# Optimization experiments

Measured on AMD Instinct MI355X. Metric: run time of the kernel, lower is better.

Reference implementation:

```python
"""Hybrid decoder layer: parallel stick-breaking attention and forgetting attention (FoX)
branches merged by per-channel sigmoid gates (Griffin-style), followed by a gated MLP
with a causal depthwise convolution (ConvFFN). 16 learned meta tokens are prepended
before the first layer and dropped from the output.

Inputs:  x (BATCH, SEQ, D_MODEL) float32 plus learned parameters.
Output:  (BATCH, SEQ, D_MODEL).
"""
import math
import jax, jax.numpy as jnp
from jax import lax
import numpy as np

D_MODEL = 1024
BATCH = 32
SEQ = 2048
DEPTH = 1

N_META = 16
BLOCK_Q = 128
HEAD_DIM = 64
H_SB = 8
H_FOX = 8
W_SB = H_SB * HEAD_DIM
W_FOX = H_FOX * HEAD_DIM
D_FF = ((8 * D_MODEL // 3 + 127) // 128) * 128
CONV_W = 3
RMS_EPS = 1e-6
IN_SIZES = (W_SB, W_SB, W_SB, W_FOX, W_FOX, W_FOX, H_FOX, D_MODEL, D_MODEL)
IN_COLS = 3 * W_SB + 3 * W_FOX + H_FOX + 2 * D_MODEL


def rmsnorm(x, g):
    xf = x.astype(jnp.float32)
    r = lax.rsqrt(jnp.mean(xf * xf, axis=-1, keepdims=True) + RMS_EPS)
    return (xf * r).astype(x.dtype) * g


def split_heads(t, n_heads):
    b, l, _ = t.shape
    return t.reshape(b, l, n_heads, HEAD_DIM).transpose(0, 2, 1, 3)


def merge_heads(t):
    b, h, l, d = t.shape
    return t.transpose(0, 2, 1, 3).reshape(b, l, h * d)


def query_blocks(total_len):
    bounds = [(0, min(N_META, total_len))]
    for s in range(N_META, total_len, BLOCK_Q):
        bounds.append((s, min(s + BLOCK_Q, total_len)))
    return bounds


def stick_breaking_block(q, k, v, start):
    tq, tk = q.shape[2], k.shape[2]
    z = jnp.einsum('bhqd,bhkd->bhqk', q, k).astype(jnp.float32) / math.sqrt(HEAD_DIM)
    t_idx = start + jnp.arange(tq)[:, None]
    s_idx = jnp.arange(tk)[None, :]
    strict = s_idx < t_idx
    log_beta = jax.nn.log_sigmoid(z)
    log_keep = jnp.where(strict, jax.nn.log_sigmoid(-z), 0.0)
    after = lax.cumsum(log_keep, axis=3, reverse=True) - log_keep
    w = jnp.where(strict, jnp.exp(log_beta + after), 0.0)
    return jnp.einsum('bhqk,bhkd->bhqd', w.astype(v.dtype), v)


def forgetting_block(q, k, v, cum_log_f, start):
    tq, tk = q.shape[2], k.shape[2]
    z = jnp.einsum('bhqd,bhkd->bhqk', q, k).astype(jnp.float32) / math.sqrt(HEAD_DIM)
    z = z + cum_log_f[:, :, start:start + tq, None] - cum_log_f[:, :, None, :tk]
    t_idx = start + jnp.arange(tq)[:, None]
    s_idx = jnp.arange(tk)[None, :]
    z = jnp.where(s_idx <= t_idx, z, -jnp.inf)
    p = jax.nn.softmax(z, axis=-1)
    return jnp.einsum('bhqk,bhkd->bhqd', p.astype(v.dtype), v)


def hybrid_mixer(h, w_in, b_forget, w_branch_sb, w_branch_fox, w_out):
    total_len = h.shape[1]
    proj = h @ w_in
    split_at = np.cumsum(IN_SIZES)[:-1].tolist()
    q_sb, k_sb, v_sb, q_fx, k_fx, v_fx, f_logit, g_sb, g_fx = jnp.split(proj, split_at, axis=-1)
    q_sb, k_sb, v_sb = split_heads(q_sb, H_SB), split_heads(k_sb, H_SB), split_heads(v_sb, H_SB)
    q_fx, k_fx, v_fx = split_heads(q_fx, H_FOX), split_heads(k_fx, H_FOX), split_heads(v_fx, H_FOX)
    log_f = jax.nn.log_sigmoid(f_logit.astype(jnp.float32) + b_forget.astype(jnp.float32))
    cum_log_f = jnp.cumsum(log_f, axis=1).transpose(0, 2, 1)

    out_sb, out_fx = [], []
    for start, end in query_blocks(total_len):
        out_sb.append(stick_breaking_block(q_sb[:, :, start:end], k_sb[:, :, :end], v_sb[:, :, :end], start))
        out_fx.append(forgetting_block(q_fx[:, :, start:end], k_fx[:, :, :end], v_fx[:, :, :end], cum_log_f, start))
    o_sb = merge_heads(jnp.concatenate(out_sb, axis=2))
    o_fx = merge_heads(jnp.concatenate(out_fx, axis=2))

    merged = jax.nn.sigmoid(g_sb) * (o_sb @ w_branch_sb) + jax.nn.sigmoid(g_fx) * (o_fx @ w_branch_fox)
    return merged @ w_out


def conv_ffn(h, w_up, conv_w, w_down):
    total_len = h.shape[1]
    u = h @ w_up
    u_pad = jnp.pad(u, ((0, 0), (CONV_W - 1, 0), (0, 0)))
    uc = sum(conv_w[j] * u_pad[:, j:j + total_len] for j in range(CONV_W))
    a, b = jnp.split(uc, 2, axis=-1)
    return (jax.nn.silu(a) * b) @ w_down


def setup_inputs(seed: int = 0) -> dict:
    key = jax.random.key(seed)
    ks = jax.random.split(key, 14)
    f32 = jnp.float32
    x = jax.random.normal(ks[0], (BATCH, SEQ, D_MODEL), f32)
    meta_tokens = jax.random.normal(ks[1], (N_META, D_MODEL), f32)
    norm_mix_g = 1.0 + 0.02 * jax.random.normal(ks[2], (DEPTH, D_MODEL), f32)
    w_in = jax.random.normal(ks[3], (DEPTH, D_MODEL, IN_COLS), f32) * D_MODEL ** -0.5
    b_forget = jnp.linspace(1.0, 6.0, H_FOX, dtype=f32)[None, :] + 0.1 * jax.random.normal(ks[4], (DEPTH, H_FOX), f32)
    w_branch_sb = jax.random.normal(ks[5], (DEPTH, W_SB, D_MODEL), f32) * W_SB ** -0.5
    w_branch_fox = jax.random.normal(ks[6], (DEPTH, W_FOX, D_MODEL), f32) * W_FOX ** -0.5
    w_out = jax.random.normal(ks[7], (DEPTH, D_MODEL, D_MODEL), f32) * D_MODEL ** -0.5
    norm_ffn_g = 1.0 + 0.02 * jax.random.normal(ks[8], (DEPTH, D_MODEL), f32)
    w_up = jax.random.normal(ks[9], (DEPTH, D_MODEL, 2 * D_FF), f32) * D_MODEL ** -0.5
    conv_w = jax.random.normal(ks[10], (DEPTH, CONV_W, 2 * D_FF), f32) * CONV_W ** -0.5
    w_down = jax.random.normal(ks[11], (DEPTH, D_FF, D_MODEL), f32) * D_FF ** -0.5
    norm_final_g = 1.0 + 0.02 * jax.random.normal(ks[12], (D_MODEL,), f32)
    return {"x": x, "meta_tokens": meta_tokens, "norm_mix_g": norm_mix_g, "w_in": w_in,
            "b_forget": b_forget, "w_branch_sb": w_branch_sb, "w_branch_fox": w_branch_fox,
            "w_out": w_out, "norm_ffn_g": norm_ffn_g, "w_up": w_up, "conv_w": conv_w,
            "w_down": w_down, "norm_final_g": norm_final_g}


def reference(x, meta_tokens, norm_mix_g, w_in, b_forget, w_branch_sb, w_branch_fox,
              w_out, norm_ffn_g, w_up, conv_w, w_down, norm_final_g):
    b = x.shape[0]
    meta = jnp.broadcast_to(meta_tokens[None].astype(x.dtype), (b, N_META, D_MODEL))
    h = jnp.concatenate([meta, x], axis=1)
    for layer in range(DEPTH):
        h = h + hybrid_mixer(rmsnorm(h, norm_mix_g[layer]), w_in[layer], b_forget[layer],
                             w_branch_sb[layer], w_branch_fox[layer], w_out[layer])
        h = h + conv_ffn(rmsnorm(h, norm_ffn_g[layer]), w_up[layer], conv_w[layer], w_down[layer])
    return rmsnorm(h, norm_final_g)[:, N_META:]
```

## Files before the change

### kernel.hip

```cpp
#include <hip/hip_runtime.h>
#include <hip/hip_cooperative_groups.h>
#include <cstdio>
#include <cstdint>
namespace cg = cooperative_groups;

#define LAS __attribute__((address_space(3)))
typedef unsigned short bf16_t;
typedef short bf16x8 __attribute__((ext_vector_type(8)));
typedef short s16x4 __attribute__((ext_vector_type(4)));
typedef float f32x2 __attribute__((ext_vector_type(2)));
typedef float f32x4 __attribute__((ext_vector_type(4)));
typedef float f32x16 __attribute__((ext_vector_type(16)));
typedef unsigned u32x2 __attribute__((ext_vector_type(2)));
typedef unsigned u32x4 __attribute__((ext_vector_type(4)));
typedef __bf16 bf16x2_t __attribute__((ext_vector_type(2)));

constexpr int NB = 32, SEQ = 2048, NMETA = 16, L = SEQ + NMETA, D = 1024, M = NB * L, DFF = 2816;
constexpr int NQKV = 3072, NGATE = 2048, NIN = 5120, INCOLS = 5128, NUP = 2 * DFF;
constexpr float EPS = 1e-6f, LOG2E = 1.4426950408889634f, C2 = 0.125f * LOG2E;
static_assert(M % 256 == 0, "M tiles");

constexpr size_t MiB = 1u << 20;
constexpr size_t WS_BAR = 800 * 1024, WS_BAR_BYTES = 16384;
constexpr size_t WS_SS1 = 0, WS_SS2 = 512 * 1024, WS_FL = 1 * MiB, WS_CUM = 4 * MiB, WS_METAH = 7 * MiB;
// ... 89 lines not shown
            PG8_LDA(At, 0, 1); PG8_STAGE(PG8_SB(0, 0), b2, voffB); PG8_STAGE(PG8_SB(0, 1), b2 + hstB, voffB); PG8_STAGE(PG8_SA(0, 0), a2, voffA);
            PG8_WAIT_V(8); PG8_WAIT_L(0); PG8_BAR; PG8_MMA(1, 0, At, B0); PG8_MMA(1, 1, At, B1); PG8_BAR; PG8_SCHED;
            PG8_LDB(B0, 1, 0); PG8_LDB(B1, 1, 1); PG8_SCHED; PG8_LDA(At, 1, 0); PG8_STAGE(PG8_SA(0, 1), a2 + hstA, voffA);
            PG8_WAIT_V(8); PG8_WAIT_L(0); PG8_BAR; PG8_MMA(0, 0, At, B0); PG8_MMA(0, 1, At, B1); PG8_BAR; PG8_SCHED;
            PG8_LDA(At, 1, 1); PG8_STAGE(PG8_SB(1, 0), b3, voffB); PG8_STAGE(PG8_SB(1, 1), b3 + hstB, voffB); PG8_STAGE(PG8_SA(1, 0), a3, voffA);
            PG8_WAIT_V(8); PG8_WAIT_L(0); PG8_BAR; PG8_MMA(1, 0, At, B0); PG8_MMA(1, 1, At, B1); PG8_BAR; PG8_SCHED;
        }
        if (wr == 0) PG8_BAR;
        E(acc, cur, wr, wc, fr, fq);
        if (!has_next) break;
#pragma unroll
        for (int a = 0; a < 2; ++a)
#pragma unroll
            for (int b = 0; b < 2; ++b)
#pragma unroll
                for (int m = 0; m < 4; ++m)
#pragma unroll
                    for (int n = 0; n < 2; ++n) acc[a][b][m][n] = (f32x4){0.f, 0.f, 0.f, 0.f};
        cur = nxt; cA = nA; cB = nB; ++ui;
        if (wr == 1) PG8_BAR;
    }
    PG8_WAIT_V(0);
    PG8_BAR;
#undef PG8_SA
#undef PG8_SB
#undef PG8_STAGE
#undef PG8_LDA
#undef PG8_LDB
#undef PG8_MMA
}

typedef f32x4 Acc[2][2][4][2];
struct EpiIn {
    bf16_t* QKV; bf16_t* G;
    __device__ __forceinline__ void operator()(const Acc& acc, const Unit& u, int wr, int wc, int fr, int fq) const {
        const int row0 = u.pm * BM + wr * 64 + fr; const bool gate = u.pn >= 12;
        bf16_t* base; int ldc; float sc = 1.f;
        if (!gate) { base = QKV + u.pn * 256; ldc = NQKV; if (u.pn == 0 || u.pn == 1 || u.pn == 6 || u.pn == 7) sc = C2; } else { base = G + (u.pn - 12) * 256; ldc = NGATE; }
        const int col0 = wc * 32 + 8 * fq;
#pragma unroll
        for (int ai = 0; ai < 2; ++ai)
#pragma unroll
            for (int m = 0; m < 4; ++m) { bf16_t* rowp = base + (size_t)(row0 + ai * HALF + m * 16) * ldc + col0;
#pragma unroll
                for (int bj = 0; bj < 2; ++bj) { f32x4 v0 = acc[ai][bj][m][0], v1 = acc[ai][bj][m][1];
                    if (gate) {
#pragma unroll
                        for (int j = 0; j < 4; ++j) { v0[j] = sigmoid_(v0[j]); v1[j] = sigmoid_(v1[j]); } }
                    else { v0 = v0 * sc; v1 = v1 * sc; }
                    u32x4 w; w.x = cvtpk(v0[0], v0[1]); w.y = cvtpk(v0[2], v0[3]); w.z = cvtpk(v1[0], v1[1]); w.w = cvtpk(v1[2], v1[3]);
                    *(u32x4*)(rowp + bj * HALF) = w; } }
    }
};
template <int PASS> struct EpiBr {
    const bf16_t* G; bf16_t* MG;
    __device__ __forceinline__ void operator()(const Acc& acc, const Unit& u, int wr, int wc, int fr, int fq) const {
        const int row0 = u.pm * BM + wr * 64 + fr, col0 = u.pn * BM + wc * 32 + 8 * fq;
#pragma unroll
        for (int ai = 0; ai < 2; ++ai)
#pragma unroll
            for (int m = 0; m < 4; ++m) { const size_t row = (size_t)(row0 + ai * HALF + m * 16);
                const bf16_t* gp = G + row * NGATE + PASS * 1024 + col0; bf16_t* mp = MG + row * D + col0;
#pragma unroll
                for (int bj = 0; bj < 2; ++bj) { const u32x4 gv = *(const u32x4*)(gp + bj * HALF); f32x4 v0 = acc[ai][bj][m][0], v1 = acc[ai][bj][m][1];
                    v0[0] *= bflo(gv.x); v0[1] *= bfhi(gv.x); v0[2] *= bflo(gv.y); v0[3] *= bfhi(gv.y); v1[0] *= bflo(gv.z); v1[1] *= bfhi(gv.z); v1[2] *= bflo(gv.w); v1[3] *= bfhi(gv.w);
                    if (PASS == 1) { const u32x4 tv = *(const u32x4*)(mp + bj * HALF);
                        v0[0] += bflo(tv.x); v0[1] += bfhi(tv.x); v0[2] += bflo(tv.y); v0[3] += bfhi(tv.y); v1[0] += bflo(tv.z); v1[1] += bfhi(tv.z); v1[2] += bflo(tv.w); v1[3] += bfhi(tv.w); }
                    u32x4 w; w.x = cvtpk(v0[0], v0[1]); w.y = cvtpk(v0[2], v0[3]); w.z = cvtpk(v1[0], v1[1]); w.w = cvtpk(v1[2], v1[3]);
                    *(u32x4*)(mp + bj * HALF) = w; } }
    }
};
struct EpiOut {
    const float* x; const float* meta; float* out; float* metah; bf16_t* H1B; float* ss1;
    __device__ __forceinline__ void operator()(const Acc& acc, const Unit& u, int wr, int wc, int fr, int fq) const {
        const int row0 = u.pm * BM + wr * 64 + fr, col0 = u.pn * BM + wc * 32 + 8 * fq;
#pragma unroll
        for (int ai = 0; ai < 2; ++ai)
#pragma unroll
            for (int m = 0; m < 4; ++m) { const int row = row0 + ai * HALF + m * 16; const int b = row / L, t = row - b * L;
                const float* hs = (t < NMETA) ? meta + (size_t)t * D : x + ((size_t)b * SEQ + (t - NMETA)) * D;
                float* hd = (t < NMETA) ? metah + ((size_t)b * NMETA + t) * D : out + ((size_t)b * SEQ + (t - NMETA)) * D;
                float ss = 0.f;
#pragma unroll
                for (int bj = 0; bj < 2; ++bj) { const int c = col0 + bj * HALF;
// ... 63 lines not shown
#pragma unroll
            for (int m = 0; m < 4; ++m) {
                const f32x4 a0 = acc[ai][0][m][0], a1 = acc[ai][0][m][1], b0 = acc[ai][1][m][0], b1 = acc[ai][1][m][1];
                float v[8];
#pragma unroll
                for (int j = 0; j < 4; ++j) { v[j] = a0[j] * sigmoid_(a0[j]) * b0[j]; v[4 + j] = a1[j] * sigmoid_(a1[j]) * b1[j]; }
                if ((okst >> (ai * 4 + m)) & 1u) { u32x4 w; w.x = cvtpk(v[0], v[1]); w.y = cvtpk(v[2], v[3]); w.z = cvtpk(v[4], v[5]); w.w = cvtpk(v[6], v[7]);
                    const int grow = R0 + ai * HALF + wr * 64 + m * 16 + fr, bb = grow / L, arow = grow - bb * L - NMETA + bb * SEQ; *(u32x4*)(ACT + (size_t)arow * DFF + chn) = w; }
                __builtin_amdgcn_sched_barrier(0);
            }
    }
};
struct EpiDown {
    float* out; float* ss2;
    __device__ __forceinline__ void operator()(const Acc& acc, const Unit& u, int wr, int wc, int fr, int fq) const {
        const int row0 = u.pm * BM + wr * 64 + fr, col0 = u.pn * BM + wc * 32 + 8 * fq;
#pragma unroll
        for (int ai = 0; ai < 2; ++ai)
#pragma unroll
            for (int m = 0; m < 4; ++m) { const int row = row0 + ai * HALF + m * 16; float* hd = out + (size_t)row * D; float ss = 0.f;
#pragma unroll
                for (int bj = 0; bj < 2; ++bj) { const int c = col0 + bj * HALF;
                    const f32x4 h0 = *(const f32x4*)(hd + c), h1 = *(const f32x4*)(hd + c + 4);
                    const f32x4 v0 = acc[ai][bj][m][0] + h0, v1 = acc[ai][bj][m][1] + h1;
                    *(f32x4*)(hd + c) = v0; *(f32x4*)(hd + c + 4) = v1;
                    ss += (v0[0] * v0[0] + v0[1] * v0[1]) + (v0[2] * v0[2] + v0[3] * v0[3]) + (v1[0] * v1[0] + v1[1] * v1[1]) + (v1[2] * v1[2] + v1[3] * v1[3]); }
                ss += __shfl_xor(ss, 16); ss += __shfl_xor(ss, 32);
                if (fq == 0) unsafeAtomicAdd(ss2 + row, ss); }
    }
};
}

namespace att {
constexpr int SLOT = 16384, LDS_KB = 2 * SLOT;
__device__ __forceinline__ int crow(int r, int hi) { return (r & 3) + 8 * (r >> 2) + 4 * hi; }
__device__ __forceinline__ s16x4 vtr(const LAS unsigned char* p) { return __builtin_bit_cast(s16x4, __builtin_amdgcn_ds_read_tr16_b64_v4i16((LAS s16x4*)p)); }

template <bool FOX>
__device__ __forceinline__ void unit(const bf16_t* QKV, bf16_t* O, const float* cum, int b, int h, int qt0, int nact, int NT, LAS unsigned char* lds) {
    const int tid = threadIdx.x, lane = tid & 63, r32 = lane & 31, hi = lane >> 5; const int wid = __builtin_amdgcn_readfirstlane(tid >> 6);
    const long rowbase = (long)b * L; const int colq = (FOX ? 1536 : 0) + h * 64, colk = colq + 512, colv = colq + 1024;
    const int tw0 = qt0 + 32 * wid, tq = tw0 + r32;
    LAS float* kbs = (LAS float*)(lds + LDS_KB);
    if (FOX) { for (int p = tid; p < 64 * NT; p += 512) { const int t = p - 48; kbs[p] = (t >= 0 && t < L) ? -cum[t] : 0.f; } }
    const int kkK = lane, kkV = 16 * (wid & 3) + (lane >> 2);
    const bf16_t* kcol = QKV + colk + wid * 8; const bf16_t* vcol = QKV + colv + (wid >> 2) * 32 + (lane & 3) * 8;
#define ATT_ISSUE(i, slot) do { const int tk_ = 64 * (i) - 48; int ta_ = tk_ + kkK; ta_ = ta_ < 0 ? 0 : ta_; int tb_ = tk_ + kkV; tb_ = tb_ < 0 ? 0 : tb_; \
        __builtin_amdgcn_global_load_lds((const unsigned*)(kcol + (rowbase + ta_) * NQKV), (LAS unsigned*)(lds + (slot) * SLOT + wid * 1024), 16, 0, 0); \
        __builtin_amdgcn_global_load_lds((const unsigned*)(vcol + (rowbase + tb_) * NQKV), (LAS unsigned*)(lds + (slot) * SLOT + 8192 + wid * 1024), 16, 0, 0); } while (0)
    ATT_ISSUE(FOX ? 0 : NT - 1, 0);
    bf16x8 qr[4];
    { const int tqc = tq < 0 ? 0 : tq; const bf16_t* qp = QKV + (rowbase + tqc) * NQKV + colq + hi * 8;
#pragma unroll
      for (int d0 = 0; d0 < 4; ++d0) qr[d0] = *(const bf16x8*)(qp + d0 * 16); }
    f32x16 o[2]; o[0] = f32x16{}; o[1] = f32x16{};
    float mref = 0.f, lsum = 0.f, carry = 0.f;
    const float him = hi == 0 ? 1.f : 0.f;
    asm volatile("s_waitcnt vmcnt(0) lgkmcnt(0)\n\ts_barrier" ::: "memory");
    for (int s = 0; s < NT; ++s) {
        const int i = FOX ? s : NT - 1 - s;
        if (s + 1 < NT) ATT_ISSUE(FOX ? s + 1 : NT - 2 - s, (s + 1) & 1);
        const int tk0 = 64 * i - 48;
        const bool skip = FOX ? (tk0 > tw0 + 31) : (tk0 >= tw0 + 31);
        if (wid < nact && !skip) {
            const LAS unsigned char* Ks = lds + (s & 1) * SLOT; const LAS unsigned char* Vs = Ks + 8192;
            const bool needmask = (i == 0) || (tk0 + 63 >= tw0);
            f32x16 p0, p1;
            if (FOX) {
#pragma unroll
                for (int g = 0; g < 4; ++g) { const f32x4 a = *(const LAS f32x4*)(kbs + 64 * i + 4 * hi + 8 * g), c = *(const LAS f32x4*)(kbs + 64 * i + 32 + 4 * hi + 8 * g);
#pragma unroll
                    for (int j = 0; j < 4; ++j) { p0[4 * g + j] = a[j] - mref; p1[4 * g + j] = c[j] - mref; } }
            } else { p0 = f32x16{}; p1 = f32x16{}; }
            const LAS unsigned char* kp = Ks + hi * 1024 + r32 * 16;
#pragma unroll
            for (int d0 = 0; d0 < 4; ++d0) { const bf16x8 a0 = *(const LAS bf16x8*)(kp + d0 * 2048), a1 = *(const LAS bf16x8*)(kp + d0 * 2048 + 512);
                p0 = __builtin_amdgcn_mfma_f32_32x32x16_bf16(a0, qr[d0], p0, 0, 0, 0); p1 = __builtin_amdgcn_mfma_f32_32x32x16_bf16(a1, qr[d0], p1, 0, 0, 0); }
            if (FOX) {
                if (needmask) {
#pragma unroll
                    for (int r = 0; r < 16; ++r) { const int tk = tk0 + crow(r, hi); if (!(tk >= 0 && tk <= tq)) p0[r] = -1e30f; if (!(tk + 32 >= 0 && tk + 32 <= tq)) p1[r] = -1e30f; } }
                float rm = p0[0];
#pragma unroll
                for (int r = 1; r < 16; ++r) rm = __builtin_fmaxf(rm, p0[r]);
#pragma unroll
                for (int r = 0; r < 16; ++r) rm = __builtin_fmaxf(rm, p1[r]);
                { auto rr = __builtin_amdgcn_permlane32_swap(__float_as_uint(rm), __float_as_uint(rm), false, false); rm = __builtin_fmaxf(__uint_as_float(rr[0]), __uint_as_float(rr[1])); }
                if (s == 0 || __any(rm > 8.f)) {
                    const float dl = (s == 0) ? rm : __builtin_fmaxf(rm, 0.f); mref += dl;
                    const float f = __builtin_amdgcn_exp2f(-dl); lsum *= f;
#pragma unroll
                    for (int r = 0; r < 16; ++r) { p0[r] -= dl; p1[r] -= dl; o[0][r] *= f; o[1][r] *= f; } }
                float sacc = 0.f;
#pragma unroll
                for (int r = 0; r < 16; ++r) { p0[r] = __builtin_amdgcn_exp2f(p0[r]); p1[r] = __builtin_amdgcn_exp2f(p1[r]); sacc += p0[r] + p1[r]; }
                lsum += sacc;
            } else {
                f32x16 s0, s1;
#pragma unroll
                for (int r = 0; r < 16; ++r) { const float z0 = __builtin_fminf(p0[r], 80.f), z1 = __builtin_fminf(p1[r], 80.f);
                    s0[r] = __builtin_amdgcn_logf(1.f + __builtin_amdgcn_exp2f(z0)); s1[r] = __builtin_amdgcn_logf(1.f + __builtin_amdgcn_exp2f(z1));
                    p0[r] = z0 - s0[r]; p1[r] = z1 - s1[r]; }
                if (needmask) {
#pragma unroll
                    for (int r = 0; r < 16; ++r) { const int tk = tk0 + crow(r, hi); const bool v0 = tk >= 0 && tk < tq, v1 = tk + 32 >= 0 && tk + 32 < tq;
                        s0[r] = v0 ? s0[r] : 0.f; p0[r] = v0 ? p0[r] : -1e30f; s1[r] = v1 ? s1[r] : 0.f; p1[r] = v1 ? p1[r] : -1e30f; } }
                float run = carry;
#pragma unroll
                for (int hf = 1; hf >= 0; --hf)
#pragma unroll
                    for (int g = 3; g >= 0; --g) {
                        f32x16& sp = hf ? s1 : s0; f32x16& pp = hf ? p1 : p0;
                        const float a2 = sp[4 * g + 3], a1 = a2 + sp[4 * g + 2], a0 = a1 + sp[4 * g + 1], G = a0 + sp[4 * g];
                        auto rr = __builtin_amdgcn_permlane32_swap(__float_as_uint(G), __float_as_uint(G), false, false);
                        const float base = run + him * __uint_as_float(rr[1]);
                        pp[4 * g + 3] = __builtin_amdgcn_exp2f(pp[4 * g + 3] - base); pp[4 * g + 2] = __builtin_amdgcn_exp2f(pp[4 * g + 2] - (base + a2));
                        pp[4 * g + 1] = __builtin_amdgcn_exp2f(pp[4 * g + 1] - (base + a1)); pp[4 * g] = __builtin_amdgcn_exp2f(pp[4 * g] - (base + a0));
                        run += __uint_as_float(rr[0]) + __uint_as_float(rr[1]);
                    }
                carry = run;
            }
            u32x4 pw[4];
#pragma unroll
            for (int k = 0; k < 2; ++k) { pw[k] = (u32x4){cvtpk(p0[8 * k], p0[8 * k + 1]), cvtpk(p0[8 * k + 2], p0[8 * k + 3]), cvtpk(p0[8 * k + 4], p0[8 * k + 5]), cvtpk(p0[8 * k + 6], p0[8 * k + 7])};
                pw[2 + k] = (u32x4){cvtpk(p1[8 * k], p1[8 * k + 1]), cvtpk(p1[8 * k + 2], p1[8 * k + 3]), cvtpk(p1[8 * k + 4], p1[8 * k + 5]), cvtpk(p1[8 * k + 6], p1[8 * k + 7])}; }
            const LAS unsigned char* vp = Vs + ((lane >> 4) & 1) * 32 + (lane & 3) * 8 + (4 * hi + ((lane & 15) >> 2)) * 64;
#pragma unroll
            for (int dh = 0; dh < 2; ++dh)
#pragma unroll
                for (int kg = 0; kg < 4; ++kg) { const s16x4 lo = vtr(vp + dh * 4096 + kg * 1024), hh = vtr(vp + dh * 4096 + kg * 1024 + 512);
                    const bf16x8 vf = (bf16x8){lo[0], lo[1], lo[2], lo[3], hh[0], hh[1], hh[2], hh[3]};
                    o[dh] = __builtin_amdgcn_mfma_f32_32x32x16_bf16(vf, __builtin_bit_cast(bf16x8, pw[kg]), o[dh], 0, 0, 0); }
        }
        asm volatile("s_waitcnt vmcnt(0) lgkmcnt(0)\n\ts_barrier" ::: "memory");
    }
#undef ATT_ISSUE
    if (wid < nact) {
        float inv = 1.f;
        if (FOX) { auto rr = __builtin_amdgcn_permlane32_swap(__float_as_uint(lsum), __float_as_uint(lsum), false, false); inv = 1.f / (__uint_as_float(rr[0]) + __uint_as_float(rr[1])); }
        if (tq >= 0) { bf16_t* op = O + (rowbase + tq) * D + (FOX ? 512 : 0) + h * 64 + 4 * hi;
#pragma unroll
            for (int dh = 0; dh < 2; ++dh)
#pragma unroll
                for (int g = 0; g < 4; ++g) { u32x2 w; w.x = cvtpk(o[dh][4 * g] * inv, o[dh][4 * g + 1] * inv); w.y = cvtpk(o[dh][4 * g + 2] * inv, o[dh][4 * g + 3] * inv);
                    *(u32x2*)(op + 32 * dh + 8 * g) = w; } }
    }
}
}

#define XB_TMO      128
#define XB_XCNT(j)  (256  + 64 * (j))
#define XB_XSUB(j)  (1280 + 64 * (j))
#define XB_XGEN(j)  (2304 + 64 * (j))
#define XB_TOP      3328
#define XB_TOPGEN   3392
#define XCD_BAR_WORDS 3456
#define XB_SPIN_CAP (1u << 18)
__device__ __forceinline__ unsigned xb_ld(unsigned* p)              { return __hip_atomic_load(p, __ATOMIC_RELAXED, __HIP_MEMORY_SCOPE_AGENT); }
__device__ __forceinline__ unsigned xb_add(unsigned* p, unsigned v) { return __hip_atomic_fetch_add(p, v, __ATOMIC_RELAXED, __HIP_MEMORY_SCOPE_AGENT); }
__device__ __forceinline__ unsigned xb_xcc_id() { return (unsigned)__builtin_amdgcn_s_getreg((3 << 11) | 20) & 0xFu; }
#define XB_SPIN(cond, bar) do { unsigned _sp = 0; while (cond) { __builtin_amdgcn_s_sleep(1); \
    if ((++_sp & 255u) == 0u) { if (xb_ld(&(bar)[XB_TMO])) break; if (_sp > XB_SPIN_CAP) { atomicAdd(&(bar)[XB_TMO], 1u); break; } } } } while (0)
struct XcdBarrier { unsigned* bar; unsigned x; volatile LAS unsigned* st; };
__device__ __forceinline__ XcdBarrier xcd_barrier_post(unsigned* bar, volatile LAS unsigned* st) {
    XcdBarrier b; b.bar = bar; b.x = xb_xcc_id(); b.st = st;
    if (threadIdx.x == 0) (void)xb_add(&bar[XB_XCNT(b.x)], 1u);
    return b;
}
__device__ __forceinline__ void xcd_barrier_complete(unsigned* bar, unsigned x, unsigned& nloc, unsigned& nx) {
    const unsigned G = gridDim.x * gridDim.y * gridDim.z;
// ... 37 lines not shown
    __syncthreads();
}

__device__ __forceinline__ void transpose_item(const float* W, int ldw, int K, bf16_t* WT, int k0, int dst0, int src0, const float* kscale, LAS float* scr, int lane) {
#pragma unroll 8
    for (int i = 0; i < 32; ++i) { const int kk = 2 * i + (lane >> 5); float v = W[(size_t)(k0 + kk) * ldw + src0 + (lane & 31)]; if (kscale) v *= kscale[k0 + kk]; scr[kk * 33 + (lane & 31)] = v; }
    asm volatile("s_waitcnt lgkmcnt(0)" ::: "memory");
    const int c = lane & 7;
#pragma unroll
    for (int j = 0; j < 4; ++j) { const int n = (lane >> 3) + 8 * j; const LAS float* s = scr + (8 * c) * 33 + n;
        u32x4 o; o.x = cvtpk(s[0 * 33], s[1 * 33]); o.y = cvtpk(s[2 * 33], s[3 * 33]); o.z = cvtpk(s[4 * 33], s[5 * 33]); o.w = cvtpk(s[6 * 33], s[7 * 33]);
        *(u32x4*)(WT + (size_t)(dst0 + n) * K + k0 + 8 * c) = o; }
    asm volatile("s_waitcnt lgkmcnt(0)" ::: "memory");
}

struct Args { const float *x, *meta, *g1, *w_in, *bf, *wbsb, *wbfx, *wout, *g2, *wup, *convw, *wdown, *gf; float* out; unsigned char* ws; };

constexpr int LDS_BYTES = 147456;
__global__ void __launch_bounds__(512, 2) fwd_mega(Args a) {
    extern __shared__ __attribute__((aligned(16))) unsigned char lds_[];
    LAS unsigned char* lds = (LAS unsigned char*)lds_;
    cg::grid_group grid = cg::this_grid();
    const int tid = threadIdx.x, lane = tid & 63, wave = __builtin_amdgcn_readfirstlane(tid >> 6);
    const int G = gridDim.x, bx = blockIdx.x;
    const int gw = bx * 8 + wave, NGW = G * 8;
    unsigned char* ws = a.ws;
    volatile LAS unsigned* misc = (volatile LAS unsigned*)(lds + LDS_BYTES - 64);
    if (tid < 16) misc[tid] = 0u;
    __syncthreads();
    const XcdBarrier xbar = xcd_barrier_post((unsigned*)(ws + WS_BAR), misc);
    float* ss1 = (float*)(ws + WS_SS1); float* ss2 = (float*)(ws + WS_SS2); float* fl = (float*)(ws + WS_FL); float* cum = (float*)(ws + WS_CUM); float* metah = (float*)(ws + WS_METAH);
    bf16_t* Win_t = (bf16_t*)(ws + WS_WIN); bf16_t* Wbsb_t = (bf16_t*)(ws + WS_WBSB); bf16_t* Wbfx_t = (bf16_t*)(ws + WS_WBFX); bf16_t* Wout_t = (bf16_t*)(ws + WS_WOUT);
    bf16_t* Wup_t = (bf16_t*)(ws + WS_WUP); bf16_t* Wdn_t = (bf16_t*)(ws + WS_WDN);
    bf16_t* XN = (bf16_t*)(ws + WS_XN); bf16_t* QKV = (bf16_t*)(ws + WS_QKV); bf16_t* GT = (bf16_t*)(ws + WS_G); bf16_t* H1B = GT; bf16_t* ACT = QKV; bf16_t* MG = XN; bf16_t* OB = (bf16_t*)(ws + WS_O);

    {
        LAS float* scr = (LAS float*)(lds + wave * 8704);
        LAS float* wfl = (LAS float*)(lds + 69632);
        for (int idx = tid; idx < 8192; idx += 512) { const int k = idx >> 3, j = idx & 7; wfl[j * 1024 + k] = a.w_in[(size_t)k * INCOLS + NQKV + j]; }
        for (int i = bx * 512 + tid; i < M; i += G * 512) { ss1[i] = 0.f; if (i < NB * SEQ) ss2[i] = 0.f; }
        constexpr int I_IN = 16 * 160, I_BR = 8 * 32, I_OUT = 16 * 32, I_UP = 16 * 176, I_DN = 44 * 32;
        constexpr int NITEMS = I_IN + 2 * I_BR + I_OUT + I_UP + I_DN;
        for (int it = gw; it < NITEMS; it += NGW) {
            int r = it;
            if (r < I_IN) { const int kb = r / 160, nb = r % 160, d0 = 32 * nb; transpose_item(a.w_in, INCOLS, D, Win_t, 64 * kb, d0, d0 < NQKV ? d0 : d0 + 8, nullptr, scr, lane); continue; } r -= I_IN;
            if (r < I_BR) { const int kb = r / 32, nb = r % 32; transpose_item(a.wbsb, D, 512, Wbsb_t, 64 * kb, 32 * nb, 32 * nb, nullptr, scr, lane); continue; } r -= I_BR;
            if (r < I_BR) { const int kb = r / 32, nb = r % 32; transpose_item(a.wbfx, D, 512, Wbfx_t, 64 * kb, 32 * nb, 32 * nb, nullptr, scr, lane); continue; } r -= I_BR;
            if (r < I_OUT) { const int kb = r / 32, nb = r % 32; transpose_item(a.wout, D, D, Wout_t, 64 * kb, 32 * nb, 32 * nb, nullptr, scr, lane); continue; } r -= I_OUT;
            if (r < I_UP) { const int kb = r / 176, nb = r % 176, d0 = 32 * nb, pn = d0 >> 8, bj = (d0 >> 7) & 1, j = d0 & 127;
                transpose_item(a.wup, NUP, D, Wup_t, 64 * kb, d0, bj * DFF + 128 * pn + j, a.g2, scr, lane); continue; } r -= I_UP;
            { const int kb = r / 32, nb = r % 32; transpose_item(a.wdown, D, DFF, Wdn_t, 64 * kb, 32 * nb, 32 * nb, nullptr, scr, lane); }
        }
        __syncthreads();
        f32x4 gv[4];
#pragma unroll
        for (int j = 0; j < 4; ++j) gv[j] = ((const f32x4*)a.g1)[lane + 64 * j];
        for (int m = gw; m < M; m += NGW) {
            const int b = m / L, t = m - b * L;
            const f32x4* xr = (const f32x4*)((t < NMETA) ? a.meta + (size_t)t * D : a.x + ((size_t)b * SEQ + (t - NMETA)) * D) + lane;
            f32x4 v[4]; float s = 0.f;
#pragma unroll
            for (int j = 0; j < 4; ++j) { v[j] = xr[64 * j]; s += (v[j].x * v[j].x + v[j].y * v[j].y) + (v[j].z * v[j].z + v[j].w * v[j].w); }
            const float r = __builtin_amdgcn_rsqf(wave_sum(s) * (1.f / D) + EPS);
#pragma unroll
            for (int j = 0; j < 4; ++j) v[j] = v[j] * r * gv[j];
            u32x2* o8 = (u32x2*)(XN + (size_t)m * D) + lane;
#pragma unroll
            for (int j = 0; j < 4; ++j) { u32x2 w; w.x = cvtpk(v[j].x, v[j].y); w.y = cvtpk(v[j].z, v[j].w); o8[64 * j] = w; }
            float mine = 0.f;
#pragma unroll
            for (int jj = 0; jj < 8; ++jj) { float d = 0.f;
#pragma unroll
                for (int j = 0; j < 4; ++j) { const f32x4 w = *(const LAS f32x4*)(wfl + jj * 1024 + 4 * (lane + 64 * j)); d += (v[j].x * w.x + v[j].y * w.y) + (v[j].z * w.z + v[j].w * w.w); }
                d = wave_sum(d); if (lane == jj) mine = d; }
            if (lane < 8) fl[(size_t)m * 8 + lane] = mine;
        }
    }
    grid.sync();

    {
        pg8::Gemm g{XN, Win_t, D, D, 256, 0}; pg8::StaticOrder S; S.init(M / 256, NIN / 256, G, bx);
        pg8::EpiIn E{QKV, GT};
        pg8::gemm_phase<pg8::EpiIn>(lds, g, S, E);
        if (wave == 0) for (int seq = bx; seq < NB * 8; seq += G) { const int b = seq >> 3, h = seq & 7; const float bias = a.bf[h]; float carry = 0.f;
            for (int c = 0; c < (L + 63) / 64; ++c) { const int t = 64 * c + lane; float v = 0.f;
                if (t < L) { const float xx = fl[((size_t)b * L + t) * 8 + h] + bias; v = __builtin_fminf(xx, 0.f) * LOG2E - __builtin_amdgcn_logf(1.f + __builtin_amdgcn_exp2f(-__builtin_fabsf(xx) * LOG2E)); }
#pragma unroll
                for (int o = 1; o < 64; o <<= 1) { const float n = __shfl_up(v, o); if (lane >= o) v += n; }
                if (t < L) cum[(size_t)seq * L + t] = carry + v;
                carry += __shfl(v, 63); } }
    }
    xcd_barrier(xbar);

#ifndef ATT_REPEAT
#define ATT_REPEAT 1
#endif
    for (int rep = 0; rep < ATT_REPEAT; ++rep)
    for (int bh = bx; bh < NB * 8; bh += G) {
        const int b = bh >> 3, h = bh & 7;
        for (int jj = 0; jj < 9; ++jj) { const int j = 7 - jj; const bool mt = j < 0; att::unit<false>(QKV, OB, nullptr, b, h, mt ? -16 : NMETA + 256 * j, mt ? 1 : 8, mt ? 1 : 4 * j + 5, lds); }
        for (int jj = 0; jj < 9; ++jj) { const int j = 7 - jj; const bool mt = j < 0; att::unit<true>(QKV, OB, cum + (size_t)bh * L, b, h, mt ? -16 : NMETA + 256 * j, mt ? 1 : 8, mt ? 1 : 4 * j + 5, lds); }
    }
    xcd_barrier(xbar);

    {
        pg8::StaticOrder S; S.init(M / 256, D / 256, G, bx);
        { pg8::Gemm g{OB, Wbsb_t, D, 512, 256, 0}; pg8::EpiBr<0> E{GT, MG}; pg8::gemm_phase<pg8::EpiBr<0>>(lds, g, S, E); }
        { pg8::Gemm g{OB + 512, Wbfx_t, D, 512, 256, 0}; pg8::EpiBr<1> E{GT, MG}; pg8::gemm_phase<pg8::EpiBr<1>>(lds, g, S, E); }
    }
    xcd_barrier(xbar);

    {
        pg8::Gemm g{MG, Wout_t, D, D, 256, 0}; pg8::StaticOrder S; S.init(M / 256, D / 256, G, bx);
        pg8::EpiOut E{a.x, a.meta, a.out, metah, H1B, ss1};
        pg8::gemm_phase<pg8::EpiOut>(lds, g, S, E);
    }
    xcd_barrier(xbar);

    {
        pg8::Gemm g{H1B, Wup_t, D, D, 254, -2}; pg8::StaticOrder S; S.init(261, NUP / 256, G, bx);
        pg8::EpiUp E{ss1, a.convw, ACT, (LAS float*)(lds + pg8::STAGE_BYTES)};
        pg8::gemm_phase<pg8::EpiUp>(lds, g, S, E);
    }
    xcd_barrier(xbar);

    {
        pg8::Gemm g{ACT, Wdn_t, DFF, DFF, 256, 0}; pg8::StaticOrder S; S.init(NB * SEQ / 256, D / 256, G, bx);
        pg8::EpiDown E{a.out, ss2};
        pg8::gemm_phase<pg8::EpiDown>(lds, g, S, E);
    }
    xcd_barrier(xbar);

    {
        f32x4 gv[4];
// ... 34 lines not shown
```

Measured before the change: 3.279 ms.

## Head-major K/V layout, 4-slot prefetch and software-pipelined QK in attention

The input-projection epilogue now writes K and V into a head-major contiguous layout with an XOR swizzle, and Q into a compact D-wide buffer. The attention unit uses four LDS slots with three tiles in flight instead of double buffering. QK^T for the next tile is computed while PV runs for the current one, and V transposed reads are issued early. Stick-breaking weights are rewritten from log-space cumulative sums into products of sigmoid complements, which trades log/exp work for multiplies. The risks are more LDS and register use, and possible underflow or precision differences from the multiplicative form.

```diff
diff --git a/kernel.hip b/kernel.hip
--- a/kernel.hip
+++ b/kernel.hip
@@ -145,24 +145,28 @@
 
 typedef f32x4 Acc[2][2][4][2];
 struct EpiIn {
-    bf16_t* QKV; bf16_t* G;
+    bf16_t* Qb; bf16_t* KVH; bf16_t* G;
     __device__ __forceinline__ void operator()(const Acc& acc, const Unit& u, int wr, int wc, int fr, int fq) const {
-        const int row0 = u.pm * BM + wr * 64 + fr; const bool gate = u.pn >= 12;
-        bf16_t* base; int ldc; float sc = 1.f;
-        if (!gate) { base = QKV + u.pn * 256; ldc = NQKV; if (u.pn == 0 || u.pn == 1 || u.pn == 6 || u.pn == 7) sc = C2; } else { base = G + (u.pn - 12) * 256; ldc = NGATE; }
-        const int col0 = wc * 32 + 8 * fq;
+        const int row0 = u.pm * BM + wr * 64 + fr; const int pn = u.pn;
+        const bool gate = pn >= 12, isq = (pn < 2) || (pn == 6) || (pn == 7);
+        const int kind = (pn < 6) ? ((pn - 2) >> 1) : 2 + ((pn - 8) >> 1);
 #pragma unroll
         for (int ai = 0; ai < 2; ++ai)
 #pragma unroll
-            for (int m = 0; m < 4; ++m) { bf16_t* rowp = base + (size_t)(row0 + ai * HALF + m * 16) * ldc + col0;
+            for (int m = 0; m < 4; ++m) { const int row = row0 + ai * HALF + m * 16;
+                bf16_t* rowp; int bjstride;
+                if (gate) { rowp = G + (size_t)row * NGATE + (pn - 12) * 256 + wc * 32 + 8 * fq; bjstride = HALF; }
+                else if (isq) { rowp = Qb + (size_t)row * D + (pn < 2 ? pn * 256 : 512 + (pn - 6) * 256) + wc * 32 + 8 * fq; bjstride = HALF; }
+                else { const int b = row / L, t = row - b * L; const int head = 4 * (pn & 1) + (wc >> 1);
+                    rowp = KVH + ((size_t)((kind * NB + b) * 8 + head) * L + t) * 64 + (wc & 1) * 32 + 8 * fq; bjstride = 2 * L * 64; }
 #pragma unroll
                 for (int bj = 0; bj < 2; ++bj) { f32x4 v0 = acc[ai][bj][m][0], v1 = acc[ai][bj][m][1];
                     if (gate) {
 #pragma unroll
                         for (int j = 0; j < 4; ++j) { v0[j] = sigmoid_(v0[j]); v1[j] = sigmoid_(v1[j]); } }
-                    else { v0 = v0 * sc; v1 = v1 * sc; }
+                    else if (isq) { v0 = v0 * C2; v1 = v1 * C2; }
                     u32x4 w; w.x = cvtpk(v0[0], v0[1]); w.y = cvtpk(v0[2], v0[3]); w.z = cvtpk(v1[0], v1[1]); w.w = cvtpk(v1[2], v1[3]);
-                    *(u32x4*)(rowp + bj * HALF) = w; } }
+                    *(u32x4*)(rowp + (size_t)bj * bjstride) = w; } }
     }
 };
 template <int PASS> struct EpiBr {
@@ -292,110 +296,143 @@
 }
 
 namespace att {
-constexpr int SLOT = 16384, LDS_KB = 2 * SLOT;
+constexpr int SLOT = 16384, LDS_KB = 4 * SLOT;
+__device__ __forceinline__ void glds16(const void* gsrc, unsigned lds_dst) { unsigned keep;
+    asm volatile("s_mov_b32 %0, m0\n\ts_mov_b32 m0, %2\n\ts_nop 0\n\tglobal_load_lds_dwordx4 %1, off\n\ts_mov_b32 m0, %0" : "=&s"(keep) : "v"(gsrc), "s"(lds_dst) : "memory"); }
 __device__ __forceinline__ int crow(int r, int hi) { return (r & 3) + 8 * (r >> 2) + 4 * hi; }
 __device__ __forceinline__ s16x4 vtr(const LAS unsigned char* p) { return __builtin_bit_cast(s16x4, __builtin_amdgcn_ds_read_tr16_b64_v4i16((LAS s16x4*)p)); }
 
 template <bool FOX>
-__device__ __forceinline__ void unit(const bf16_t* QKV, bf16_t* O, const float* cum, int b, int h, int qt0, int nact, int NT, LAS unsigned char* lds) {
+__device__ __forceinline__ void unit(const bf16_t* Qb, const bf16_t* KVH, bf16_t* O, const float* cum, int b, int h, int qt0, int nact, int NT, LAS unsigned char* lds) {
     const int tid = threadIdx.x, lane = tid & 63, r32 = lane & 31, hi = lane >> 5; const int wid = __builtin_amdgcn_readfirstlane(tid >> 6);
-    const long rowbase = (long)b * L; const int colq = (FOX ? 1536 : 0) + h * 64, colk = colq + 512, colv = colq + 1024;
+    const long rowbase = (long)b * L; const int colq = (FOX ? 512 : 0) + h * 64;
+    const bf16_t* Kh = KVH + (size_t)(((FOX ? 2 : 0) * NB + b) * 8 + h) * L * 64; const bf16_t* Vh = KVH + (size_t)(((FOX ? 3 : 1) * NB + b) * 8 + h) * L * 64;
     const int tw0 = qt0 + 32 * wid, tq = tw0 + r32;
+    const bool active = wid < nact;
     LAS float* kbs = (LAS float*)(lds + LDS_KB);
     if (FOX) { for (int p = tid; p < 64 * NT; p += 512) { const int t = p - 48; kbs[p] = (t >= 0 && t < L) ? -cum[t] : 0.f; } }
-    const int kkK = lane, kkV = 16 * (wid & 3) + (lane >> 2);
-    const bf16_t* kcol = QKV + colk + wid * 8; const bf16_t* vcol = QKV + colv + (wid >> 2) * 32 + (lane & 3) * 8;
+    const int kkK = 8 * wid + (lane >> 3), kkV = 16 * (wid & 3) + (lane >> 2);
+    const bf16_t* kcol = Kh + (((lane & 7) ^ ((kkK >> 1) & 7)) * 8); const bf16_t* vcol = Vh + (wid >> 2) * 32 + (lane & 3) * 8;
+    const unsigned lds0 = (unsigned)(uintptr_t)lds;
+#define ATT_TILE(s_) (FOX ? (s_) : NT - 1 - (s_))
 #define ATT_ISSUE(i, slot) do { const int tk_ = 64 * (i) - 48; int ta_ = tk_ + kkK; ta_ = ta_ < 0 ? 0 : ta_; int tb_ = tk_ + kkV; tb_ = tb_ < 0 ? 0 : tb_; \
-        __builtin_amdgcn_global_load_lds((const unsigned*)(kcol + (rowbase + ta_) * NQKV), (LAS unsigned*)(lds + (slot) * SLOT + wid * 1024), 16, 0, 0); \
-        __builtin_amdgcn_global_load_lds((const unsigned*)(vcol + (rowbase + tb_) * NQKV), (LAS unsigned*)(lds + (slot) * SLOT + 8192 + wid * 1024), 16, 0, 0); } while (0)
-    ATT_ISSUE(FOX ? 0 : NT - 1, 0);
+        glds16(kcol + ta_ * 64, (unsigned)__builtin_amdgcn_readfirstlane(lds0 + (slot) * SLOT + wid * 1024)); \
+        glds16(vcol + tb_ * 64, (unsigned)__builtin_amdgcn_readfirstlane(lds0 + (slot) * SLOT + 8192 + wid * 1024)); } while (0)
+#define ATT_SKIP(i) (FOX ? (64 * (i) - 48 > tw0 + 31) : (64 * (i) - 48 >= tw0 + 31))
+#define ATT_QK(P0, P1, i, slot) do { \
+        if (FOX) { _Pragma("unroll") for (int g = 0; g < 4; ++g) { const f32x4 a_ = *(const LAS f32x4*)(kbs + 64 * (i) + 4 * hi + 8 * g), c_ = *(const LAS f32x4*)(kbs + 64 * (i) + 32 + 4 * hi + 8 * g); \
+            _Pragma("unroll") for (int j = 0; j < 4; ++j) { P0[4 * g + j] = a_[j] - mref; P1[4 * g + j] = c_[j] - mref; } } } else { P0 = f32x16{}; P1 = f32x16{}; } \
+        const LAS unsigned char* kp_ = lds + (slot) * SLOT + r32 * 128; \
+        _Pragma("unroll") for (int d0 = 0; d0 < 4; ++d0) { const int co_ = ((2 * d0 + hi) ^ ((r32 >> 1) & 7)) * 16; const bf16x8 a0_ = *(const LAS bf16x8*)(kp_ + co_), a1_ = *(const LAS bf16x8*)(kp_ + co_ + 4096); \
+            P0 = __builtin_amdgcn_mfma_f32_32x32x16_bf16(a0_, qr[d0], P0, 0, 0, 0); P1 = __builtin_amdgcn_mfma_f32_32x32x16_bf16(a1_, qr[d0], P1, 0, 0, 0); } } while (0)
+    asm volatile("s_waitcnt vmcnt(0)" ::: "memory");
     bf16x8 qr[4];
-    { const int tqc = tq < 0 ? 0 : tq; const bf16_t* qp = QKV + (rowbase + tqc) * NQKV + colq + hi * 8;
+    { const int tqc = tq < 0 ? 0 : tq; const bf16_t* qp = Qb + (rowbase + tqc) * D + colq + hi * 8;
 #pragma unroll
       for (int d0 = 0; d0 < 4; ++d0) qr[d0] = *(const bf16x8*)(qp + d0 * 16); }
+    asm volatile("" : "+v"(qr[0]), "+v"(qr[1]), "+v"(qr[2]), "+v"(qr[3]) :: "memory");
+    ATT_ISSUE(ATT_TILE(0), 0);
+    if (NT > 1) ATT_ISSUE(ATT_TILE(1), 1);
+    if (NT > 2) ATT_ISSUE(ATT_TILE(2), 2);
     f32x16 o[2]; o[0] = f32x16{}; o[1] = f32x16{};
-    float mref = 0.f, lsum = 0.f, carry = 0.f;
-    const float him = hi == 0 ? 1.f : 0.f;
-    asm volatile("s_waitcnt vmcnt(0) lgkmcnt(0)\n\ts_barrier" ::: "memory");
+    float mref = 0.f, lsum = 0.f, carry = 1.f;
+    if (NT > 2) asm volatile("s_waitcnt vmcnt(2) lgkmcnt(0)\n\ts_barrier" ::: "memory");
+    else asm volatile("s_waitcnt vmcnt(0) lgkmcnt(0)\n\ts_barrier" ::: "memory");
+    f32x16 c0, c1;
+    bool skipc = ATT_SKIP(ATT_TILE(0));
+    if (active && !skipc) ATT_QK(c0, c1, ATT_TILE(0), 0);
     for (int s = 0; s < NT; ++s) {
-        const int i = FOX ? s : NT - 1 - s;
-        if (s + 1 < NT) ATT_ISSUE(FOX ? s + 1 : NT - 2 - s, (s + 1) & 1);
-        const int tk0 = 64 * i - 48;
-        const bool skip = FOX ? (tk0 > tw0 + 31) : (tk0 >= tw0 + 31);
-        if (wid < nact && !skip) {
-            const LAS unsigned char* Ks = lds + (s & 1) * SLOT; const LAS unsigned char* Vs = Ks + 8192;
+        const int i = ATT_TILE(s), inx = ATT_TILE(s + 1);
+        const int sl_cur = s & 3, sl_nxt = (s + 1) & 3;
+        if (s + 3 < NT) ATT_ISSUE(ATT_TILE(s + 3), (s + 3) & 3);
+        const bool skipn = (s + 1 >= NT) || ATT_SKIP(inx);
+        bf16x8 kf[8]; s16x4 vlo[8], vhi[8];
+        if (active && !skipn) { const LAS unsigned char* kp_ = lds + sl_nxt * SLOT + r32 * 128;
+#pragma unroll
+            for (int d0 = 0; d0 < 4; ++d0) { const int co_ = ((2 * d0 + hi) ^ ((r32 >> 1) & 7)) * 16; kf[2 * d0] = *(const LAS bf16x8*)(kp_ + co_); kf[2 * d0 + 1] = *(const LAS bf16x8*)(kp_ + co_ + 4096); } }
+        if (!FOX && active && !skipc) { const LAS unsigned char* vp = lds + sl_cur * SLOT + 8192 + ((lane >> 4) & 1) * 32 + (lane & 3) * 8 + (4 * hi + ((lane & 15) >> 2)) * 64;
+#pragma unroll
+            for (int q = 0; q < 4; ++q) { vlo[q] = vtr(vp + q * 1024); vhi[q] = vtr(vp + q * 1024 + 512); } }
+        __builtin_amdgcn_sched_barrier(0);
+        if (active && !skipc) {
+            const int tk0 = 64 * i - 48;
             const bool needmask = (i == 0) || (tk0 + 63 >= tw0);
-            f32x16 p0, p1;
-            if (FOX) {
-#pragma unroll
-                for (int g = 0; g < 4; ++g) { const f32x4 a = *(const LAS f32x4*)(kbs + 64 * i + 4 * hi + 8 * g), c = *(const LAS f32x4*)(kbs + 64 * i + 32 + 4 * hi + 8 * g);
-#pragma unroll
-                    for (int j = 0; j < 4; ++j) { p0[4 * g + j] = a[j] - mref; p1[4 * g + j] = c[j] - mref; } }
-            } else { p0 = f32x16{}; p1 = f32x16{}; }
-            const LAS unsigned char* kp = Ks + hi * 1024 + r32 * 16;
-#pragma unroll
-            for (int d0 = 0; d0 < 4; ++d0) { const bf16x8 a0 = *(const LAS bf16x8*)(kp + d0 * 2048), a1 = *(const LAS bf16x8*)(kp + d0 * 2048 + 512);
-                p0 = __builtin_amdgcn_mfma_f32_32x32x16_bf16(a0, qr[d0], p0, 0, 0, 0); p1 = __builtin_amdgcn_mfma_f32_32x32x16_bf16(a1, qr[d0], p1, 0, 0, 0); }
             if (FOX) {
                 if (needmask) {
 #pragma unroll
-                    for (int r = 0; r < 16; ++r) { const int tk = tk0 + crow(r, hi); if (!(tk >= 0 && tk <= tq)) p0[r] = -1e30f; if (!(tk + 32 >= 0 && tk + 32 <= tq)) p1[r] = -1e30f; } }
-                float rm = p0[0];
-#pragma unroll
-                for (int r = 1; r < 16; ++r) rm = __builtin_fmaxf(rm, p0[r]);
-#pragma unroll
-                for (int r = 0; r < 16; ++r) rm = __builtin_fmaxf(rm, p1[r]);
+                    for (int r = 0; r < 16; ++r) { const int tk = tk0 + crow(r, hi); if (!(tk >= 0 && tk <= tq)) c0[r] = -1e30f; if (!(tk + 32 >= 0 && tk + 32 <= tq)) c1[r] = -1e30f; } }
+                float rm = __builtin_fmaxf(c0[0], c1[0]);
+#pragma unroll
+                for (int r = 1; r < 16; ++r) rm = __builtin_fmaxf(__builtin_fmaxf(rm, c0[r]), c1[r]);
                 { auto rr = __builtin_amdgcn_permlane32_swap(__float_as_uint(rm), __float_as_uint(rm), false, false); rm = __builtin_fmaxf(__uint_as_float(rr[0]), __uint_as_float(rr[1])); }
                 if (s == 0 || __any(rm > 8.f)) {
                     const float dl = (s == 0) ? rm : __builtin_fmaxf(rm, 0.f); mref += dl;
                     const float f = __builtin_amdgcn_exp2f(-dl); lsum *= f;
 #pragma unroll
-                    for (int r = 0; r < 16; ++r) { p0[r] -= dl; p1[r] -= dl; o[0][r] *= f; o[1][r] *= f; } }
+                    for (int r = 0; r < 16; ++r) { c0[r] -= dl; c1[r] -= dl; o[0][r] *= f; o[1][r] *= f; }
+                }
                 float sacc = 0.f;
 #pragma unroll
-                for (int r = 0; r < 16; ++r) { p0[r] = __builtin_amdgcn_exp2f(p0[r]); p1[r] = __builtin_amdgcn_exp2f(p1[r]); sacc += p0[r] + p1[r]; }
+                for (int r = 0; r < 16; ++r) { c0[r] = __builtin_amdgcn_exp2f(c0[r]); c1[r] = __builtin_amdgcn_exp2f(c1[r]); sacc += c0[r] + c1[r]; }
                 lsum += sacc;
             } else {
-                f32x16 s0, s1;
-#pragma unroll
-                for (int r = 0; r < 16; ++r) { const float z0 = __builtin_fminf(p0[r], 80.f), z1 = __builtin_fminf(p1[r], 80.f);
-                    s0[r] = __builtin_amdgcn_logf(1.f + __builtin_amdgcn_exp2f(z0)); s1[r] = __builtin_amdgcn_logf(1.f + __builtin_amdgcn_exp2f(z1));
-                    p0[r] = z0 - s0[r]; p1[r] = z1 - s1[r]; }
+                f32x16 k0, k1;
+#pragma unroll
+                for (int r = 0; r < 16; ++r) { k0[r] = __builtin_amdgcn_rcpf(1.f + __builtin_amdgcn_exp2f(c0[r])); k1[r] = __builtin_amdgcn_rcpf(1.f + __builtin_amdgcn_exp2f(c1[r])); c0[r] = 1.f - k0[r]; c1[r] = 1.f - k1[r]; }
                 if (needmask) {
 #pragma unroll
                     for (int r = 0; r < 16; ++r) { const int tk = tk0 + crow(r, hi); const bool v0 = tk >= 0 && tk < tq, v1 = tk + 32 >= 0 && tk + 32 < tq;
-                        s0[r] = v0 ? s0[r] : 0.f; p0[r] = v0 ? p0[r] : -1e30f; s1[r] = v1 ? s1[r] : 0.f; p1[r] = v1 ? p1[r] : -1e30f; } }
+                        k0[r] = v0 ? k0[r] : 1.f; c0[r] = v0 ? c0[r] : 0.f; k1[r] = v1 ? k1[r] : 1.f; c1[r] = v1 ? c1[r] : 0.f; } }
                 float run = carry;
 #pragma unroll
                 for (int hf = 1; hf >= 0; --hf)
 #pragma unroll
                     for (int g = 3; g >= 0; --g) {
-                        f32x16& sp = hf ? s1 : s0; f32x16& pp = hf ? p1 : p0;
-                        const float a2 = sp[4 * g + 3], a1 = a2 + sp[4 * g + 2], a0 = a1 + sp[4 * g + 1], G = a0 + sp[4 * g];
+                        f32x16& kk = hf ? k1 : k0; f32x16& pp = hf ? c1 : c0;
+                        const float G = (kk[4 * g] * kk[4 * g + 1]) * (kk[4 * g + 2] * kk[4 * g + 3]);
                         auto rr = __builtin_amdgcn_permlane32_swap(__float_as_uint(G), __float_as_uint(G), false, false);
-                        const float base = run + him * __uint_as_float(rr[1]);
-                        pp[4 * g + 3] = __builtin_amdgcn_exp2f(pp[4 * g + 3] - base); pp[4 * g + 2] = __builtin_amdgcn_exp2f(pp[4 * g + 2] - (base + a2));
-                        pp[4 * g + 1] = __builtin_amdgcn_exp2f(pp[4 * g + 1] - (base + a1)); pp[4 * g] = __builtin_amdgcn_exp2f(pp[4 * g] - (base + a0));
-                        run += __uint_as_float(rr[0]) + __uint_as_float(rr[1]);
+                        const float t3 = run * (hi == 0 ? __uint_as_float(rr[1]) : 1.f);
+                        const float t2 = t3 * kk[4 * g + 3], t1 = t2 * kk[4 * g + 2], t0 = t1 * kk[4 * g + 1];
+                        pp[4 * g + 3] *= t3; pp[4 * g + 2] *= t2; pp[4 * g + 1] *= t1; pp[4 * g] *= t0;
+                        run *= __uint_as_float(rr[0]) * __uint_as_float(rr[1]);
                     }
                 carry = run;
             }
             u32x4 pw[4];
 #pragma unroll
-            for (int k = 0; k < 2; ++k) { pw[k] = (u32x4){cvtpk(p0[8 * k], p0[8 * k + 1]), cvtpk(p0[8 * k + 2], p0[8 * k + 3]), cvtpk(p0[8 * k + 4], p0[8 * k + 5]), cvtpk(p0[8 * k + 6], p0[8 * k + 7])};
-                pw[2 + k] = (u32x4){cvtpk(p1[8 * k], p1[8 * k + 1]), cvtpk(p1[8 * k + 2], p1[8 * k + 3]), cvtpk(p1[8 * k + 4], p1[8 * k + 5]), cvtpk(p1[8 * k + 6], p1[8 * k + 7])}; }
-            const LAS unsigned char* vp = Vs + ((lane >> 4) & 1) * 32 + (lane & 3) * 8 + (4 * hi + ((lane & 15) >> 2)) * 64;
+            for (int k = 0; k < 2; ++k) { pw[k] = (u32x4){cvtpk(c0[8 * k], c0[8 * k + 1]), cvtpk(c0[8 * k + 2], c0[8 * k + 3]), cvtpk(c0[8 * k + 4], c0[8 * k + 5]), cvtpk(c0[8 * k + 6], c0[8 * k + 7])};
+                pw[2 + k] = (u32x4){cvtpk(c1[8 * k], c1[8 * k + 1]), cvtpk(c1[8 * k + 2], c1[8 * k + 3]), cvtpk(c1[8 * k + 4], c1[8 * k + 5]), cvtpk(c1[8 * k + 6], c1[8 * k + 7])}; }
+            { const LAS unsigned char* vp = lds + sl_cur * SLOT + 8192 + ((lane >> 4) & 1) * 32 + (lane & 3) * 8 + (4 * hi + ((lane & 15) >> 2)) * 64;
+              if (FOX) {
+#pragma unroll
+                  for (int q = 0; q < 4; ++q) { vlo[q] = vtr(vp + q * 1024); vhi[q] = vtr(vp + q * 1024 + 512); } }
+#pragma unroll
+              for (int q = 0; q < 4; ++q) { vlo[4 + q] = vtr(vp + 4096 + q * 1024); vhi[4 + q] = vtr(vp + 4096 + q * 1024 + 512); } }
 #pragma unroll
             for (int dh = 0; dh < 2; ++dh)
 #pragma unroll
-                for (int kg = 0; kg < 4; ++kg) { const s16x4 lo = vtr(vp + dh * 4096 + kg * 1024), hh = vtr(vp + dh * 4096 + kg * 1024 + 512);
-                    const bf16x8 vf = (bf16x8){lo[0], lo[1], lo[2], lo[3], hh[0], hh[1], hh[2], hh[3]};
+                for (int kg = 0; kg < 4; ++kg) { const int q = dh * 4 + kg;
+                    const bf16x8 vf = (bf16x8){vlo[q][0], vlo[q][1], vlo[q][2], vlo[q][3], vhi[q][0], vhi[q][1], vhi[q][2], vhi[q][3]};
                     o[dh] = __builtin_amdgcn_mfma_f32_32x32x16_bf16(vf, __builtin_bit_cast(bf16x8, pw[kg]), o[dh], 0, 0, 0); }
         }
-        asm volatile("s_waitcnt vmcnt(0) lgkmcnt(0)\n\ts_barrier" ::: "memory");
+        if (active && !skipn) {
+            if (FOX) {
+#pragma unroll
+                for (int g = 0; g < 4; ++g) { const f32x4 a_ = *(const LAS f32x4*)(kbs + 64 * inx + 4 * hi + 8 * g), c_ = *(const LAS f32x4*)(kbs + 64 * inx + 32 + 4 * hi + 8 * g);
+#pragma unroll
+                    for (int j = 0; j < 4; ++j) { c0[4 * g + j] = a_[j] - mref; c1[4 * g + j] = c_[j] - mref; } }
+            } else { c0 = f32x16{}; c1 = f32x16{}; }
+#pragma unroll
+            for (int d0 = 0; d0 < 4; ++d0) { c0 = __builtin_amdgcn_mfma_f32_32x32x16_bf16(kf[2 * d0], qr[d0], c0, 0, 0, 0); c1 = __builtin_amdgcn_mfma_f32_32x32x16_bf16(kf[2 * d0 + 1], qr[d0], c1, 0, 0, 0); } }
+        skipc = skipn;
+        if (s + 3 < NT) asm volatile("s_waitcnt vmcnt(2) lgkmcnt(0)\n\ts_barrier" ::: "memory");
+        else asm volatile("s_waitcnt vmcnt(0) lgkmcnt(0)\n\ts_barrier" ::: "memory");
     }
 #undef ATT_ISSUE
-    if (wid < nact) {
+#undef ATT_TILE
+#undef ATT_SKIP
+#undef ATT_QK
+    if (active) {
         float inv = 1.f;
         if (FOX) { auto rr = __builtin_amdgcn_permlane32_swap(__float_as_uint(lsum), __float_as_uint(lsum), false, false); inv = 1.f / (__uint_as_float(rr[0]) + __uint_as_float(rr[1])); }
         if (tq >= 0) { bf16_t* op = O + (rowbase + tq) * D + (FOX ? 512 : 0) + h * 64 + 4 * hi;
@@ -499,7 +536,7 @@
     float* ss1 = (float*)(ws + WS_SS1); float* ss2 = (float*)(ws + WS_SS2); float* fl = (float*)(ws + WS_FL); float* cum = (float*)(ws + WS_CUM); float* metah = (float*)(ws + WS_METAH);
     bf16_t* Win_t = (bf16_t*)(ws + WS_WIN); bf16_t* Wbsb_t = (bf16_t*)(ws + WS_WBSB); bf16_t* Wbfx_t = (bf16_t*)(ws + WS_WBFX); bf16_t* Wout_t = (bf16_t*)(ws + WS_WOUT);
     bf16_t* Wup_t = (bf16_t*)(ws + WS_WUP); bf16_t* Wdn_t = (bf16_t*)(ws + WS_WDN);
-    bf16_t* XN = (bf16_t*)(ws + WS_XN); bf16_t* QKV = (bf16_t*)(ws + WS_QKV); bf16_t* GT = (bf16_t*)(ws + WS_G); bf16_t* H1B = GT; bf16_t* ACT = QKV; bf16_t* MG = XN; bf16_t* OB = (bf16_t*)(ws + WS_O);
+    bf16_t* XN = (bf16_t*)(ws + WS_XN); bf16_t* QKV = (bf16_t*)(ws + WS_QKV); bf16_t* GT = (bf16_t*)(ws + WS_G); bf16_t* H1B = GT; bf16_t* ACT = QKV; bf16_t* MG = XN; bf16_t* OB = (bf16_t*)(ws + WS_O); bf16_t* KVHB = (bf16_t*)(ws + WS_QKV + 129 * MiB);
 
     {
         LAS float* scr = (LAS float*)(lds + wave * 8704);
@@ -547,7 +584,7 @@
 
     {
         pg8::Gemm g{XN, Win_t, D, D, 256, 0}; pg8::StaticOrder S; S.init(M / 256, NIN / 256, G, bx);
-        pg8::EpiIn E{QKV, GT};
+        pg8::EpiIn E{QKV, KVHB, GT};
         pg8::gemm_phase<pg8::EpiIn>(lds, g, S, E);
         if (wave == 0) for (int seq = bx; seq < NB * 8; seq += G) { const int b = seq >> 3, h = seq & 7; const float bias = a.bf[h]; float carry = 0.f;
             for (int c = 0; c < (L + 63) / 64; ++c) { const int t = 64 * c + lane; float v = 0.f;
@@ -565,8 +602,8 @@
     for (int rep = 0; rep < ATT_REPEAT; ++rep)
     for (int bh = bx; bh < NB * 8; bh += G) {
         const int b = bh >> 3, h = bh & 7;
-        for (int jj = 0; jj < 9; ++jj) { const int j = 7 - jj; const bool mt = j < 0; att::unit<false>(QKV, OB, nullptr, b, h, mt ? -16 : NMETA + 256 * j, mt ? 1 : 8, mt ? 1 : 4 * j + 5, lds); }
-        for (int jj = 0; jj < 9; ++jj) { const int j = 7 - jj; const bool mt = j < 0; att::unit<true>(QKV, OB, cum + (size_t)bh * L, b, h, mt ? -16 : NMETA + 256 * j, mt ? 1 : 8, mt ? 1 : 4 * j + 5, lds); }
+        for (int jj = 0; jj < 9; ++jj) { const int j = 7 - jj; const bool mt = j < 0; att::unit<false>(QKV, KVHB, OB, nullptr, b, h, mt ? -16 : NMETA + 256 * j, mt ? 1 : 8, mt ? 1 : 4 * j + 5, lds); }
+        for (int jj = 0; jj < 9; ++jj) { const int j = 7 - jj; const bool mt = j < 0; att::unit<true>(QKV, KVHB, OB, cum + (size_t)bh * L, b, h, mt ? -16 : NMETA + 256 * j, mt ? 1 : 8, mt ? 1 : 4 * j + 5, lds); }
     }
     xcd_barrier(xbar);
 
```

New measurement: 3.222 ms. No clear change (-1.7%).
